# Optimization experiments

Hardware: AMD Instinct MI355X
Metric: run time of the kernel (lower is better)

Reference implementation:

```python
"""One layer of a bidirectional hybrid encoder trunk (Hymba-style parallel head groups).

Layer (pre-RMSNorm everywhere, shared residual stream):
  x = x + 1/2 * SwiGLU_1(RMSNorm(x))                      # macaron first half-step FFN
  h = RMSNorm(x); P = h @ W_in                            # ONE combined projection
  P -> [A: q,k,v for 8 dilated-attention heads | B: q,k,v for 8 differential heads]
  A: QK-norm + partial rotary, LongNet mixture of dilated sliding windows
     (128,1),(512,4),(2048,16), centred, keys gathered by stride,
     per-pattern outputs combined by their softmax denominators
  B: QK-norm + partial rotary, differential attention softmax(Q1K1) - lam*softmax(Q2K2)
  per-head output RMS norms, concat over head groups, ONE output projection W_out
  x = x + mix
  x = x + 1/2 * SwiGLU_2(RMSNorm(x))                      # macaron second half-step FFN

Input x: (BATCH, SEQ, D_MODEL) float32. Output: (BATCH, SEQ, D_MODEL).
"""
import jax, jax.numpy as jnp
from jax import lax
import numpy as np

D_MODEL = 2048
BATCH = 2
SEQ = 4096
DEPTH = 1

HEAD_DIM = 128
MIX_WIDTH = D_MODEL
A_WIDTH = MIX_WIDTH // 2
B_WIDTH = MIX_WIDTH - A_WIDTH
A_HEADS = A_WIDTH // HEAD_DIM
B_SUB_DIM = HEAD_DIM // 2
B_HEADS = B_WIDTH // (2 * B_SUB_DIM)
B_VDIM = 2 * B_SUB_DIM
IN_WIDTH = 3 * A_WIDTH + 3 * B_WIDTH
D_FF = 5632
ROPE_THETA = 500000.0
ROPE_FRACTION = 4
DILATED_PATTERNS = ((128, 1), (512, 4), (2048, 16))
Q_BLOCK = 128
EPS = 1e-6


def rms_norm(x, g):
    x32 = x.astype(jnp.float32)
    y = x32 * lax.rsqrt(jnp.mean(x32 * x32, axis=-1, keepdims=True) + EPS)
    return (y * g.astype(jnp.float32)).astype(x.dtype)


def swiglu_ffn(x, g, w_in, w_out):
    h = rms_norm(x, g)
    gate, up = jnp.split(h @ w_in, 2, axis=-1)
    return (jax.nn.silu(gate) * up) @ w_out


def partial_rope(x):
    S, hd = x.shape[1], x.shape[-1]
    rd = hd // ROPE_FRACTION
    half = rd // 2
    inv = ROPE_THETA ** (-jnp.arange(0, rd, 2, dtype=jnp.float32) / rd)
    ang = jnp.arange(S, dtype=jnp.float32)[:, None] * inv[None, :]
    bshape = (S,) + (1,) * (x.ndim - 3) + (half,)
    cos = jnp.cos(ang).reshape(bshape).astype(x.dtype)
    sin = jnp.sin(ang).reshape(bshape).astype(x.dtype)
    x1, x2, xp = x[..., :half], x[..., half:rd], x[..., rd:]
    return jnp.concatenate([x1 * cos - x2 * sin, x2 * cos + x1 * sin, xp], axis=-1)


def dilated_offsets():
    offs = []
    for window, dil in DILATED_PATTERNS:
        half = window // (2 * dil)
        offs.append(dil * jnp.arange(-half, half + 1, dtype=jnp.int32))
    return offs


def dilated_mixture_attention(q, k, v):
    B, H, S, hd = q.shape
    scale = hd ** -0.5
    offsets = dilated_offsets()

    def block(i):
        start = i * Q_BLOCK
        qb = lax.dynamic_slice_in_dim(q, start, Q_BLOCK, axis=2)
        pos = start + jnp.arange(Q_BLOCK, dtype=jnp.int32)
        outs, lses = [], []
        for offs in offsets:
            kpos = pos[:, None] + offs[None, :]
            valid = (kpos >= 0) & (kpos < S)
            idx = jnp.clip(kpos, 0, S - 1)
            kg = k[:, :, idx]
            vg = v[:, :, idx]
            s = jnp.einsum('bhqd,bhqkd->bhqk', qb, kg).astype(jnp.float32) * scale
            s = jnp.where(valid[None, None], s, -jnp.inf)
            lse = jax.nn.logsumexp(s, axis=-1)
            p = jnp.exp(s - lse[..., None])
            outs.append(jnp.einsum('bhqk,bhqkd->bhqd', p.astype(v.dtype), vg))
            lses.append(lse)
        o = jnp.stack(outs, axis=3)
        w = jax.nn.softmax(jnp.stack(lses, axis=-1), axis=-1)
        return jnp.einsum('bhqg,bhqgd->bhqd', w.astype(v.dtype), o)

    out = lax.map(block, jnp.arange(S // Q_BLOCK))
    return out.transpose(1, 2, 0, 3, 4).reshape(B, H, S, hd)


def differential_attention(q, k, v, lam):
    B, H, S = q.shape[:3]
    scale = q.shape[-1] ** -0.5

    def block(i):
        qb = lax.dynamic_slice_in_dim(q, i * Q_BLOCK, Q_BLOCK, axis=2)
        s = jnp.einsum('bhqcd,bhkcd->bhcqk', qb, k).astype(jnp.float32) * scale
        p = jax.nn.softmax(s, axis=-1)
        a = p[:, :, 0] - lam * p[:, :, 1]
        return jnp.einsum('bhqk,bhkd->bhqd', a.astype(v.dtype), v)

    out = lax.map(block, jnp.arange(S // Q_BLOCK))
    return out.transpose(1, 2, 0, 3, 4).reshape(B, H, S, v.shape[-1])


def hybrid_layer(x, layer_idx, ffn1_norm, ffn1_w_in, ffn1_w_out, mix_norm, w_in,
                 a_q_norm, a_k_norm, b_q_norm, b_k_norm,
                 lambda_q1, lambda_k1, lambda_q2, lambda_k2,
                 a_out_norm, b_out_norm, w_out, ffn2_norm, ffn2_w_in, ffn2_w_out):
    B, S, _ = x.shape
    x = x + 0.5 * swiglu_ffn(x, ffn1_norm, ffn1_w_in, ffn1_w_out)

    h = rms_norm(x, mix_norm)
    proj = h @ w_in
    a_q, a_k, a_v, b_q, b_k, b_v = jnp.split(
        proj, np.cumsum([A_WIDTH] * 3 + [B_WIDTH] * 2).tolist(), axis=-1)

    a_q = partial_rope(rms_norm(a_q.reshape(B, S, A_HEADS, HEAD_DIM), a_q_norm))
    a_k = partial_rope(rms_norm(a_k.reshape(B, S, A_HEADS, HEAD_DIM), a_k_norm))
    a_v = a_v.reshape(B, S, A_HEADS, HEAD_DIM)
    a_o = dilated_mixture_attention(a_q.transpose(0, 2, 1, 3), a_k.transpose(0, 2, 1, 3),
                                    a_v.transpose(0, 2, 1, 3))
    a_o = rms_norm(a_o, a_out_norm)

    b_q = partial_rope(rms_norm(b_q.reshape(B, S, B_HEADS, 2, B_SUB_DIM), b_q_norm))
    b_k = partial_rope(rms_norm(b_k.reshape(B, S, B_HEADS, 2, B_SUB_DIM), b_k_norm))
    b_v = b_v.reshape(B, S, B_HEADS, B_VDIM)
    lambda_init = 0.8 - 0.6 * float(np.exp(-0.3 * layer_idx))
    lam = (jnp.exp(jnp.sum(lambda_q1.astype(jnp.float32) * lambda_k1.astype(jnp.float32)))
           - jnp.exp(jnp.sum(lambda_q2.astype(jnp.float32) * lambda_k2.astype(jnp.float32)))
           + lambda_init)
    b_o = differential_attention(b_q.transpose(0, 2, 1, 3, 4), b_k.transpose(0, 2, 1, 3, 4),
                                 b_v.transpose(0, 2, 1, 3), lam)
    b_o = rms_norm(b_o, b_out_norm) * (1.0 - lambda_init)

    mixed = jnp.concatenate([a_o.transpose(0, 2, 1, 3).reshape(B, S, A_WIDTH),
                             b_o.transpose(0, 2, 1, 3).reshape(B, S, B_WIDTH)], axis=-1)
    x = x + mixed @ w_out

    x = x + 0.5 * swiglu_ffn(x, ffn2_norm, ffn2_w_in, ffn2_w_out)
    return x


def setup_inputs(seed: int = 0) -> dict:
    key = jax.random.key(seed)
    ks = jax.random.split(key, 20)
    f32 = jnp.float32

    def nrm(k, shape, scale):
        return jax.random.normal(k, shape, f32) * scale

    def gain(k, shape):
        return 1.0 + 0.02 * jax.random.normal(k, shape, f32)

    return {
        "x": jax.random.normal(ks[0], (BATCH, SEQ, D_MODEL), f32),
        "ffn1_norm": gain(ks[1], (DEPTH, D_MODEL)),
        "ffn1_w_in": nrm(ks[2], (DEPTH, D_MODEL, 2 * D_FF), D_MODEL ** -0.5),
        "ffn1_w_out": nrm(ks[3], (DEPTH, D_FF, D_MODEL), D_FF ** -0.5),
        "mix_norm": gain(ks[4], (DEPTH, D_MODEL)),
        "w_in": nrm(ks[5], (DEPTH, D_MODEL, IN_WIDTH), D_MODEL ** -0.5),
        "a_q_norm": gain(ks[6], (DEPTH, HEAD_DIM)),
        "a_k_norm": gain(ks[7], (DEPTH, HEAD_DIM)),
        "b_q_norm": gain(ks[8], (DEPTH, B_SUB_DIM)),
        "b_k_norm": gain(ks[9], (DEPTH, B_SUB_DIM)),
        "lambda_q1": nrm(ks[10], (DEPTH, B_SUB_DIM), 0.1),
        "lambda_k1": nrm(ks[11], (DEPTH, B_SUB_DIM), 0.1),
        "lambda_q2": nrm(ks[12], (DEPTH, B_SUB_DIM), 0.1),
        "lambda_k2": nrm(ks[13], (DEPTH, B_SUB_DIM), 0.1),
        "a_out_norm": gain(ks[14], (DEPTH, HEAD_DIM)),
        "b_out_norm": gain(ks[15], (DEPTH, B_VDIM)),
        "w_out": nrm(ks[16], (DEPTH, MIX_WIDTH, D_MODEL), MIX_WIDTH ** -0.5),
        "ffn2_norm": gain(ks[17], (DEPTH, D_MODEL)),
        "ffn2_w_in": nrm(ks[18], (DEPTH, D_MODEL, 2 * D_FF), D_MODEL ** -0.5),
        "ffn2_w_out": nrm(ks[19], (DEPTH, D_FF, D_MODEL), D_FF ** -0.5),
    }


def reference(x, ffn1_norm, ffn1_w_in, ffn1_w_out, mix_norm, w_in,
              a_q_norm, a_k_norm, b_q_norm, b_k_norm,
              lambda_q1, lambda_k1, lambda_q2, lambda_k2,
              a_out_norm, b_out_norm, w_out, ffn2_norm, ffn2_w_in, ffn2_w_out):
    for l in range(DEPTH):
        x = hybrid_layer(x, l, ffn1_norm[l], ffn1_w_in[l], ffn1_w_out[l], mix_norm[l], w_in[l],
                         a_q_norm[l], a_k_norm[l], b_q_norm[l], b_k_norm[l],
                         lambda_q1[l], lambda_k1[l], lambda_q2[l], lambda_k2[l],
                         a_out_norm[l], b_out_norm[l], w_out[l],
                         ffn2_norm[l], ffn2_w_in[l], ffn2_w_out[l])
    return x
```

## Files before the change

### kernel.hip

```cpp
#include <hip/hip_runtime.h>
#include <hip/hip_cooperative_groups.h>
#include <cstdio>
#include <cstdint>
#include <cmath>
namespace cg = cooperative_groups;
namespace pg8 {
#define PG8_LAS __attribute__((address_space(3)))
typedef unsigned short bf16_t;
typedef short bf16x8 __attribute__((ext_vector_type(8)));
typedef float f32x4 __attribute__((ext_vector_type(4)));
typedef unsigned u32x4 __attribute__((ext_vector_type(4)));
constexpr int BM = 256, BK = 64, HALF = 128, HTB = HALF * BK * 2  , STAGE_BYTES = 8 * HTB, NXCD = 8, WGM = 8;

__host__ __device__ __forceinline__ int lds_byte(int r, int c) { const int st = (r >> 4) * 2 + (c >> 5), rr = r & 15, cc = c & 31, ob = rr * 64 + cc * 2; return st * 1024 + (ob ^ (((ob >> 9) & 1) << 5)); }
__host__ __device__ __forceinline__ void stage_rc(int b, int& R, int& C) { const int st = b / 1024, sb = b % 1024, swz = sb ^ (((sb >> 9) & 1) << 5); R = (st >> 1) * 16 + swz / 64; C = (st & 1) * 32 + (swz % 64) / 2; }
__host__ __device__ __forceinline__ int perm32(int rho) { const int n = rho >> 4, i = rho & 15; return 8 * (i >> 2) + 4 * n + (i & 3); }

struct Unit { int pm, pn; };
struct Gemm { const bf16_t* A; const bf16_t* Bt; int M, N, K; };

struct StaticOrder {
    int nM, nN, nwg, G, c;
    __host__ __device__ void init(int M, int N, int G_, int c_) { nM = M / BM; nN = N / BM; nwg = nM * nN; G = G_; c = c_; }
    __host__ __device__ bool next(int i, Unit& u) const {
// ... 94 lines not shown
            for (int ai = 0; ai < 2; ++ai)
#pragma unroll
                for (int m = 0; m < 4; ++m)
#pragma unroll
                    for (int bj = 0; bj < 2; ++bj) {
                        const f32x4 a = acc[ai][bj][m][0], b = acc[ai][bj][m][1];
                        float s = ((a[0] * a[0] + a[1] * a[1]) + (a[2] * a[2] + a[3] * a[3])) + ((b[0] * b[0] + b[1] * b[1]) + (b[2] * b[2] + b[3] * b[3]));
                        s += __shfl_xor(s, 16); s += __shfl_xor(s, 32);
                        if (fq == 0) xch[((ai * HALF + wr * 64 + m * 16 + fr) * 2 + bj) * 4 + wc] = s;
                    }
            asm volatile("s_waitcnt lgkmcnt(0)" ::: "memory"); __builtin_amdgcn_s_barrier(); asm volatile("" ::: "memory");
            const float* gptr = gtab + (region < 2 ? region : region - 1) * 128;
            const int dbase = isA ? wc * 32 : (wc & 1) * 32;
            f32x4 gv[2]; gv[0] = *(const f32x4*)(gptr + dbase + 4 * fq); gv[1] = *(const f32x4*)(gptr + dbase + 16 + 4 * fq);
            const float qs = region == 0 ? (0.08838834764831845f * 1.4426950408889634f) : (region == 3 ? (0.125f * 1.4426950408889634f) : 1.0f);
#pragma unroll
            for (int ai = 0; ai < 2; ++ai)
#pragma unroll
                for (int m = 0; m < 4; ++m) {
                    const int rl = ai * HALF + wr * 64 + m * 16 + fr; const int spos = (u.pm * BM + rl) & 4095;
#pragma unroll
                    for (int bj = 0; bj < 2; ++bj) {
                        const f32x4 p = *(const PG8_LAS f32x4*)(xch + (rl * 2 + bj) * 4);
                        float rn;
                        if (isA) rn = __builtin_amdgcn_rsqf(((p[0] + p[1]) + (p[2] + p[3])) * (1.0f / 128.0f) + 1e-6f);
                        else rn = __builtin_amdgcn_rsqf(((wc < 2) ? (p[0] + p[1]) : (p[2] + p[3])) * (1.0f / 64.0f) + 1e-6f);
                        f32x4 v0 = acc[ai][bj][m][0] * rn * gv[0], v1 = acc[ai][bj][m][1] * rn * gv[1];
                        if (isA) {
                            if (wc == 0) {
                                const f32x4 cs = *(const f32x4*)(ropeA + spos * 16 + 4 * fq), sn = *(const f32x4*)(ropeA + 4096 * 16 + spos * 16 + 4 * fq);
                                const f32x4 x1 = v0, x2 = v1; v0 = x1 * cs - x2 * sn; v1 = x2 * cs + x1 * sn;
                            }
                        } else {
                            if ((wc & 1) == 0) {
                                const f32x4 cs = *(const f32x4*)(ropeB + spos * 8 + 4 * (fq & 1)), sn = *(const f32x4*)(ropeB + 4096 * 8 + spos * 8 + 4 * (fq & 1));
                                f32x4 pt; pt[0] = __shfl_xor(v0[0], 32); pt[1] = __shfl_xor(v0[1], 32); pt[2] = __shfl_xor(v0[2], 32); pt[3] = __shfl_xor(v0[3], 32);
                                v0 = (fq < 2) ? (v0 * cs - pt * sn) : (v0 * cs + pt * sn);
                            }
                        }
                        acc[ai][bj][m][0] = v0 * qs; acc[ai][bj][m][1] = v1 * qs;
                    }
                }
        }
        const int col0 = u.pn * BM + wc * 32 + 4 * fq;
#pragma unroll
        for (int ai = 0; ai < 2; ++ai)
#pragma unroll
            for (int m = 0; m < 4; ++m) { bf16_t* rowp = O + (size_t)(row0 + ai * HALF + m * 16) * 6144 + col0;
#pragma unroll
                for (int bj = 0; bj < 2; ++bj)
#pragma unroll
                    for (int n = 0; n < 2; ++n) { const f32x4 v = acc[ai][bj][m][n]; u32x2 w; w.x = cvt_pk_bf16(v[0], v[1]); w.y = cvt_pk_bf16(v[2], v[3]); *(u32x2*)(rowp + bj * HALF + n * 16) = w; } }
    }
};
template <class Epi, class Sched, bool ALIGN_EPI = false, bool SP2 = false>
__device__ __forceinline__ void gemm_phase(PG8_LAS unsigned char* lds, const Gemm g, const Sched& S, const Epi& E) {
    const int tid = threadIdx.x, wid = __builtin_amdgcn_readfirstlane(tid >> 6), lane = tid & 63, wr = wid >> 2, wc = wid & 3, fr = lane & 15, fq = lane >> 4;
    const int K = g.K, nt = K / BK;
    unsigned voffA[2], voffB[2];
#pragma unroll
    for (int i = 0; i < 2; ++i) { int R, C; stage_rc(tid * 16 + i * 8192, R, C); const int Rb = Epi::PERM ? ((R & ~31) + perm32(R & 31)) : R;
        voffA[i] = (unsigned)(R * K + C) * 2u; voffB[i] = (unsigned)(Rb * K + C) * 2u; }
    const size_t kstep = (size_t)(BK * 2);
    const size_t hstep = (size_t)HALF * K * 2;
    const size_t tstep = 2 * hstep;
    const unsigned ldsw = (unsigned)wid * 1024u;
    const int aoff = lds_byte(wr * 64 + fr, fq * 8), boff = lds_byte(wc * 32 + fr, fq * 8);
#define PG8_SA(b, h) (((b) * 2 + (h)) * HTB)
#define PG8_SB(b, h) ((4 + (b) * 2 + (h)) * HTB)
#define PG8_STAGE(bufoff, gbase, voff) do { _Pragma("unroll") for (int _i = 0; _i < 2; ++_i) \
        __builtin_amdgcn_global_load_lds((const unsigned*)((const char*)(gbase) + (voff)[_i]), (PG8_LAS unsigned*)(lds + (bufoff) + ldsw + _i * 8192), 16, 0, 0); } while (0)
#define PG8_LDA(dst, b, h) do { _Pragma("unroll") for (int m = 0; m < 4; ++m) _Pragma("unroll") for (int k = 0; k < 2; ++k) dst[m][k] = *(const PG8_LAS bf16x8*)(lds + PG8_SA(b, h) + aoff + m * 2048 + k * 1024); } while (0)
#define PG8_LDB(dst, b, h) do { _Pragma("unroll") for (int n = 0; n < 2; ++n) _Pragma("unroll") for (int k = 0; k < 2; ++k) dst[n][k] = *(const PG8_LAS bf16x8*)(lds + PG8_SB(b, h) + boff + n * 2048 + k * 1024); } while (0)
#define PG8_MMA(ai, bj, At, Bt) do { __builtin_amdgcn_s_setprio(1); _Pragma("unroll") for (int m = 0; m < 4; ++m) _Pragma("unroll") for (int n = 0; n < 2; ++n) _Pragma("unroll") for (int k = 0; k < 2; ++k) \
        acc[ai][bj][m][n] = __builtin_amdgcn_mfma_f32_16x16x32_bf16(Bt[n][k], At[m][k], acc[ai][bj][m][n], 0, 0, 0); __builtin_amdgcn_s_setprio(0); } while (0)
#define PG8_WAIT_V(n) asm volatile("s_waitcnt vmcnt(" #n ")" ::: "memory")
#define PG8_WAIT_L(n) asm volatile("s_waitcnt lgkmcnt(" #n ")" ::: "memory")
#define PG8_BAR __builtin_amdgcn_s_barrier()
#define PG8_SCHED __builtin_amdgcn_sched_barrier(0)
    Unit cur, nxt; int ui = 0;
    if (!S.next(0, cur)) return;
    f32x4 acc[2][2][4][2];
#pragma unroll
    for (int a = 0; a < 2; ++a)
#pragma unroll
        for (int b = 0; b < 2; ++b)
#pragma unroll
            for (int m = 0; m < 4; ++m)
#pragma unroll
                for (int n = 0; n < 2; ++n) acc[a][b][m][n] = (f32x4){0.f, 0.f, 0.f, 0.f};
    bf16x8 At[4][2], B0[2][2], B1[2][2];
    const char* cA = (const char*)g.A + (size_t)cur.pm * tstep; const char* cB = (const char*)g.Bt + (size_t)cur.pn * tstep;
    S.a_ready(cur);
    if constexpr (SP2) {
        PG8_STAGE(PG8_SB(0, 0), cB, voffB); PG8_STAGE(PG8_SB(0, 1), cB + hstep, voffB); PG8_STAGE(PG8_SA(0, 0), cA, voffA); PG8_STAGE(PG8_SA(0, 1), cA + hstep, voffA);
        if (wr == 1) PG8_BAR;
        PG8_WAIT_V(2); PG8_BAR;
        PG8_STAGE(PG8_SB(1, 0), cB + kstep, voffB); PG8_STAGE(PG8_SA(1, 0), cA + kstep, voffA); PG8_STAGE(PG8_SB(1, 1), cB + hstep + kstep, voffB);
        PG8_WAIT_V(6); PG8_BAR;
    } else {
        PG8_STAGE(PG8_SB(0, 0), cB, voffB); PG8_STAGE(PG8_SA(0, 0), cA, voffA); PG8_STAGE(PG8_SB(0, 1), cB + hstep, voffB); PG8_STAGE(PG8_SA(0, 1), cA + hstep, voffA);
        if (wr == 1) PG8_BAR;
        PG8_WAIT_V(4); PG8_BAR;
        PG8_STAGE(PG8_SB(1, 0), cB + kstep, voffB); PG8_STAGE(PG8_SA(1, 0), cA + kstep, voffA); PG8_STAGE(PG8_SB(1, 1), cB + hstep + kstep, voffB);
        PG8_WAIT_V(6); PG8_BAR;
    }
    for (;;) {
        const bool has_next = S.next(ui + 1, nxt);
        const char* nA = has_next ? (const char*)g.A + (size_t)nxt.pm * tstep : cA; const char* nB = has_next ? (const char*)g.Bt + (size_t)nxt.pn * tstep : cB;
        for (int t = 0; t < nt; t += 2) {
            const bool last = (t == nt - 2);
            const char* a1 = cA + (size_t)(t + 1) * kstep;
            const char* a2 = last ? nA : cA + (size_t)(t + 2) * kstep; const char* b2 = last ? nB : cB + (size_t)(t + 2) * kstep;
            const char* a3 = a2 + kstep; const char* b3 = b2 + kstep;
            if (last && has_next) S.a_ready(nxt);
            if constexpr (SP2) {
            PG8_LDB(B0, 0, 0); PG8_LDB(B1, 0, 1); PG8_SCHED; PG8_LDA(At, 0, 0); PG8_STAGE(PG8_SA(1, 1), a1 + hstep, voffA);
            PG8_WAIT_V(8); PG8_WAIT_L(0); PG8_BAR; PG8_MMA(0, 0, At, B0); PG8_MMA(0, 1, At, B1); PG8_BAR; PG8_SCHED;
            PG8_LDA(At, 0, 1); PG8_STAGE(PG8_SB(0, 0), b2, voffB); PG8_STAGE(PG8_SB(0, 1), b2 + hstep, voffB); PG8_STAGE(PG8_SA(0, 0), a2, voffA);
            PG8_WAIT_V(8); PG8_WAIT_L(0); PG8_BAR; PG8_MMA(1, 0, At, B0); PG8_MMA(1, 1, At, B1); PG8_BAR; PG8_SCHED;
            PG8_LDB(B0, 1, 0); PG8_LDB(B1, 1, 1); PG8_SCHED; PG8_LDA(At, 1, 0); PG8_STAGE(PG8_SA(0, 1), a2 + hstep, voffA);
            PG8_WAIT_V(8); PG8_WAIT_L(0); PG8_BAR; PG8_MMA(0, 0, At, B0); PG8_MMA(0, 1, At, B1); PG8_BAR; PG8_SCHED;
            PG8_LDA(At, 1, 1); PG8_STAGE(PG8_SB(1, 0), b3, voffB); PG8_STAGE(PG8_SB(1, 1), b3 + hstep, voffB); PG8_STAGE(PG8_SA(1, 0), a3, voffA);
            PG8_WAIT_V(8); PG8_WAIT_L(0); PG8_BAR; PG8_MMA(1, 0, At, B0); PG8_MMA(1, 1, At, B1); PG8_BAR; PG8_SCHED;
            } else {
            PG8_LDB(B0, 0, 0); PG8_SCHED; PG8_LDA(At, 0, 0); PG8_STAGE(PG8_SA(1, 1), a1 + hstep, voffA);
            PG8_WAIT_L(8); PG8_BAR; PG8_WAIT_L(0); PG8_MMA(0, 0, At, B0); PG8_BAR; PG8_SCHED;
            PG8_LDB(B1, 0, 1); PG8_STAGE(PG8_SB(0, 0), b2, voffB);
            PG8_BAR; PG8_WAIT_L(0); PG8_MMA(0, 1, At, B1); PG8_BAR;
            PG8_LDA(At, 0, 1); PG8_STAGE(PG8_SA(0, 0), a2, voffA);
            PG8_BAR; PG8_WAIT_L(0); PG8_MMA(1, 0, At, B0); PG8_BAR; PG8_SCHED;
            PG8_STAGE(PG8_SB(0, 1), b2 + hstep, voffB);
            PG8_WAIT_V(6); PG8_BAR; PG8_MMA(1, 1, At, B1); PG8_BAR;
            PG8_LDB(B0, 1, 0); PG8_SCHED; PG8_LDA(At, 1, 0); PG8_STAGE(PG8_SA(0, 1), a2 + hstep, voffA);
            PG8_WAIT_L(8); PG8_BAR; PG8_WAIT_L(0); PG8_MMA(0, 0, At, B0); PG8_BAR; PG8_SCHED;
            PG8_LDB(B1, 1, 1); PG8_STAGE(PG8_SB(1, 0), b3, voffB);
            PG8_BAR; PG8_WAIT_L(0); PG8_MMA(0, 1, At, B1); PG8_BAR;
            PG8_LDA(At, 1, 1); PG8_STAGE(PG8_SA(1, 0), a3, voffA);
            PG8_BAR; PG8_WAIT_L(0); PG8_MMA(1, 0, At, B0); PG8_BAR; PG8_SCHED;
            PG8_STAGE(PG8_SB(1, 1), b3 + hstep, voffB);
            PG8_WAIT_V(6); PG8_BAR; PG8_MMA(1, 1, At, B1); PG8_BAR;
            }
        }
        if constexpr (ALIGN_EPI) { if (wr == 0) PG8_BAR; }
        if constexpr (!Epi::AFTER_DRAIN) { E(acc, cur, wr, wc, fr, fq); S.done(cur); }
        if (!has_next) break;
#pragma unroll
        for (int a = 0; a < 2; ++a)
#pragma unroll
            for (int b = 0; b < 2; ++b)
#pragma unroll
                for (int m = 0; m < 4; ++m)
#pragma unroll
                    for (int n = 0; n < 2; ++n) acc[a][b][m][n] = (f32x4){0.f, 0.f, 0.f, 0.f};
        cur = nxt; cA = nA; cB = nB; ++ui;
        if constexpr (ALIGN_EPI) { if (wr == 1) PG8_BAR; }
    }
    PG8_WAIT_V(0);
    if constexpr (!ALIGN_EPI) { if (wr == 0) PG8_BAR; }
    PG8_BAR;
    if constexpr (Epi::AFTER_DRAIN) { E.fused(acc, cur, wr, wc, fr, fq, lds, wid, lane); S.done(cur); }
#undef PG8_SA
#undef PG8_SB
#undef PG8_STAGE
#undef PG8_LDA
#undef PG8_LDB
#undef PG8_MMA
#undef PG8_WAIT_V
#undef PG8_WAIT_L
#undef PG8_BAR
#undef PG8_SCHED
}
}

namespace att {
#define LAS __attribute__((address_space(3)))
typedef unsigned short bf16_t;
typedef short bf16x8 __attribute__((ext_vector_type(8)));
typedef short s16x4 __attribute__((ext_vector_type(4)));
typedef short v4i16_t __attribute__((ext_vector_type(4)));
typedef float f32x16 __attribute__((ext_vector_type(16)));
typedef float f32x4 __attribute__((ext_vector_type(4)));
typedef unsigned u32x4 __attribute__((ext_vector_type(4)));
typedef unsigned u32x2 __attribute__((ext_vector_type(2)));
typedef float f32x2_t __attribute__((ext_vector_type(2))); typedef __bf16 bf16x2_t __attribute__((ext_vector_type(2)));
constexpr int SEQ = 4096, INW = 6144, DMODEL = 2048;
constexpr int KP = 272, VP = 320;
constexpr int DIFF_TILE = 64 * KP + 64 * VP;
constexpr int DIL_WAVE = 32 * KP + 32 * VP;
__device__ __forceinline__ unsigned cvtpk(float lo, float hi) { f32x2_t v = {lo, hi}; bf16x2_t b = __builtin_convertvector(v, bf16x2_t); return __builtin_bit_cast(unsigned, b); }
__device__ __forceinline__ int crow(int r, int hi) { return (r & 3) + 8 * (r >> 2) + 4 * hi; }
__device__ __forceinline__ s16x4 vtr(const LAS char* p) { return __builtin_bit_cast(s16x4, __builtin_amdgcn_ds_read_tr16_b64_v4i16((LAS v4i16_t*)p)); }
__device__ __forceinline__ bf16x8 packp(const f32x16& p, int s) {
    u32x4 w; w.x = cvtpk(p[8 * s], p[8 * s + 1]); w.y = cvtpk(p[8 * s + 2], p[8 * s + 3]); w.z = cvtpk(p[8 * s + 4], p[8 * s + 5]); w.w = cvtpk(p[8 * s + 6], p[8 * s + 7]);
    return __builtin_bit_cast(bf16x8, w);
}
#define MFMA32(a, b, c) __builtin_amdgcn_mfma_f32_32x32x16_bf16((a), (b), (c), 0, 0, 0)

__device__ __forceinline__ void diff_unit(LAS char* lds, const bf16_t* QKV, bf16_t* MIX, int b, int h, int qblk, float lam, float negM, const float* g_bout, int tid, int wid, int lane) {
    const int c = wid >> 2, r32 = lane & 31, hh = lane >> 5, cb = (lane >> 4) & 1, q_ = (lane & 15) >> 2, p_ = lane & 3;
    const size_t rowbase = (size_t)b * SEQ; const int q0 = qblk * 128 + (wid & 3) * 32;
    bf16x8 qf[4];
    { const bf16_t* qp = QKV + (rowbase + q0 + r32) * INW + 3072 + h * 128 + c * 64 + 8 * hh;
#pragma unroll
      for (int ks = 0; ks < 4; ++ks) qf[ks] = *(const bf16x8*)(qp + 16 * ks); }
    const int srow = tid >> 4, sch = tid & 15;
    const bf16_t* kg = QKV + (rowbase + srow) * INW + 4096 + h * 128 + sch * 8;
    const bf16_t* vg = kg + 1024;
    LAS char* kst = lds + srow * KP + sch * 16; LAS char* vst = lds + 64 * KP + srow * VP + sch * 16;
    f32x16 o[4];
#pragma unroll
    for (int i = 0; i < 4; ++i)
#pragma unroll
        for (int r = 0; r < 16; ++r) o[i][r] = 0.f;
    float lsum = 0.f;
    f32x16 negm;
#pragma unroll
    for (int r = 0; r < 16; ++r) negm[r] = negM;
    u32x4 kr0, kr1, vr0, vr1;
    kr0 = *(const u32x4*)(kg); kr1 = *(const u32x4*)(kg + (size_t)32 * INW); vr0 = *(const u32x4*)(vg); vr1 = *(const u32x4*)(vg + (size_t)32 * INW);
    *(LAS u32x4*)(kst) = kr0; *(LAS u32x4*)(kst + 32 * KP) = kr1; *(LAS u32x4*)(vst) = vr0; *(LAS u32x4*)(vst + 32 * VP) = vr1;
    __syncthreads();
    const int NT = SEQ / 64;
    const LAS char* kread = lds + r32 * KP + (c * 64 + 8 * hh) * 2;
    const LAS char* vread = lds + 64 * KP + (4 * hh + q_) * VP + (16 * cb + 4 * p_) * 2;
    for (int t = 0; t < NT; ++t) {
        const int cur = (t & 1) * DIFF_TILE, nxt = DIFF_TILE - cur;
        if (t + 1 < NT) { const size_t go = (size_t)(t + 1) * 64 * INW;
            kr0 = *(const u32x4*)(kg + go); kr1 = *(const u32x4*)(kg + go + (size_t)32 * INW); vr0 = *(const u32x4*)(vg + go); vr1 = *(const u32x4*)(vg + go + (size_t)32 * INW); }
        f32x16 p0 = negm, p1 = negm;
#pragma unroll
        for (int ks = 0; ks < 4; ++ks) {
            const bf16x8 k0 = *(const LAS bf16x8*)(kread + cur + ks * 32), k1 = *(const LAS bf16x8*)(kread + cur + 32 * KP + ks * 32);
            p0 = MFMA32(k0, qf[ks], p0); p1 = MFMA32(k1, qf[ks], p1);
        }
        float sa = 0.f, sb = 0.f;
#pragma unroll
        for (int r = 0; r < 16; ++r) { p0[r] = __builtin_amdgcn_exp2f(p0[r]); p1[r] = __builtin_amdgcn_exp2f(p1[r]); sa += p0[r]; sb += p1[r]; }
        lsum += sa + sb;
        bf16x8 pf[4]; pf[0] = packp(p0, 0); pf[1] = packp(p0, 1); pf[2] = packp(p1, 0); pf[3] = packp(p1, 1);
#pragma unroll
        for (int kst4 = 0; kst4 < 4; ++kst4)
#pragma unroll
            for (int db = 0; db < 4; ++db) {
                const LAS char* a = vread + cur + kst4 * 16 * VP + db * 64;
                const s16x4 lo = vtr(a), hi = vtr(a + 8 * VP);
                const bf16x8 vf = __builtin_shufflevector(lo, hi, 0, 1, 2, 3, 4, 5, 6, 7);
                o[db] = MFMA32(vf, pf[kst4], o[db]);
            }
        if (t + 1 < NT) { *(LAS u32x4*)(kst + nxt) = kr0; *(LAS u32x4*)(kst + nxt + 32 * KP) = kr1; *(LAS u32x4*)(vst + nxt) = vr0; *(LAS u32x4*)(vst + nxt + 32 * VP) = vr1; }
        __syncthreads();
    }
    lsum += __shfl_xor(lsum, 32);
    float inv = 1.0f / lsum; if (c == 1) inv *= lam;
    LAS float* X = (LAS float*)lds + (wid & 3) * 4096;
    if (c == 1) {
#pragma unroll
        for (int db = 0; db < 4; ++db)
#pragma unroll
            for (int r = 0; r < 16; ++r) X[(db * 32 + crow(r, hh)) * 32 + r32] = o[db][r] * inv;
    }
    __syncthreads();
    if (c == 0) {
        float ss = 0.f;
#pragma unroll
        for (int db = 0; db < 4; ++db)
#pragma unroll
            for (int r = 0; r < 16; ++r) { const float v = o[db][r] * inv - X[(db * 32 + crow(r, hh)) * 32 + r32]; o[db][r] = v; ss += v * v; }
        ss += __shfl_xor(ss, 32);
        const float rn = __builtin_amdgcn_rsqf(ss * (1.0f / 128.0f) + 1e-6f) * 0.8f;
        bf16_t* op = MIX + (rowbase + q0 + r32) * DMODEL + 1024 + h * 128;
#pragma unroll
        for (int db = 0; db < 4; ++db)
#pragma unroll
            for (int g4 = 0; g4 < 4; ++g4) { const int d0 = db * 32 + 8 * g4 + 4 * hh; const f32x4 gg = *(const f32x4*)(g_bout + d0);
                u32x2 w; w.x = cvtpk(o[db][4 * g4] * rn * gg[0], o[db][4 * g4 + 1] * rn * gg[1]); w.y = cvtpk(o[db][4 * g4 + 2] * rn * gg[2], o[db][4 * g4 + 3] * rn * gg[3]);
                *(u32x2*)(op + d0) = w; }
    }
    __syncthreads();
}

__device__ __forceinline__ void dil_unit(LAS char* wl, const bf16_t* QKV, bf16_t* MIX, int b, int h, int r16, int ib, float negM, const float* g_aout, int lane) {
    const int r32 = lane & 31, hh = lane >> 5, cb = (lane >> 4) & 1, q_ = (lane & 15) >> 2, p_ = lane & 3;
    const size_t rowbase = (size_t)b * SEQ;
    const int tq = r16 + 16 * (32 * ib + r32);
    bf16x8 qf[8];
    { const bf16_t* qp = QKV + (rowbase + tq) * INW + h * 128 + 8 * hh;
#pragma unroll
      for (int ks = 0; ks < 8; ++ks) qf[ks] = *(const bf16x8*)(qp + 16 * ks); }
    f32x16 o[4];
#pragma unroll
    for (int i = 0; i < 4; ++i)
#pragma unroll
        for (int r = 0; r < 16; ++r) o[i][r] = 0.f;
    float lsum = 0.f;
    f32x16 negm;
#pragma unroll
    for (int r = 0; r < 16; ++r) negm[r] = negM;
    const int lrow = lane >> 4, lch = lane & 15;
    const bf16_t* kvg = QKV + rowbase * INW + 1024 + h * 128 + lch * 8;
    LAS char* kst = wl + lrow * KP + lch * 16; LAS char* vst = wl + 32 * KP + lrow * VP + lch * 16;
    const LAS char* kread = wl + r32 * KP + 8 * hh * 2;
    const LAS char* vread = wl + 32 * KP + (4 * hh + q_) * VP + (16 * cb + 4 * p_) * 2;
    for (int pat = 0; pat < 3; ++pat) {
        const int sh = 4 - 2 * pat, dil = 1 << sh, sq = 16 >> sh;
        const int rc = r16 & (dil - 1), base_q = (r16 >> sh) + sq * 32 * ib, nkb = (SEQ >> sh) >> 5;
        const int qi = base_q + sq * r32;
        int lo_i = base_q - 64; if (lo_i < 0) lo_i = 0; const int kb_lo = lo_i >> 5;
        int kb_hi = (base_q + 31 * sq + 64) >> 5; if (kb_hi > nkb - 1) kb_hi = nkb - 1;
        for (int kb = kb_lo; kb <= kb_hi; ++kb) {
            u32x4 kr[8], vr[8];
#pragma unroll
            for (int i = 0; i < 8; ++i) { const int tok = rc + ((32 * kb + lrow + 4 * i) << sh); const bf16_t* gp = kvg + (size_t)tok * INW; kr[i] = *(const u32x4*)gp; vr[i] = *(const u32x4*)(gp + 1024); }
#pragma unroll
            for (int i = 0; i < 8; ++i) { *(LAS u32x4*)(kst + 4 * i * KP) = kr[i]; *(LAS u32x4*)(vst + 4 * i * VP) = vr[i]; }
            __builtin_amdgcn_fence(__ATOMIC_RELEASE, "wavefront"); __builtin_amdgcn_wave_barrier(); __builtin_amdgcn_fence(__ATOMIC_ACQUIRE, "wavefront");
            f32x16 p = negm;
#pragma unroll
            for (int ks = 0; ks < 8; ++ks) { const bf16x8 kf = *(const LAS bf16x8*)(kread + ks * 32); p = MFMA32(kf, qf[ks], p); }
            float sa = 0.f;
#pragma unroll
            for (int r = 0; r < 16; ++r) { const int dl = 32 * kb + crow(r, hh) - qi; const float e = __builtin_amdgcn_exp2f(p[r]); const float pv = (dl <= 64 && dl >= -64) ? e : 0.f; p[r] = pv; sa += pv; }
            lsum += sa;
            bf16x8 pf[2]; pf[0] = packp(p, 0); pf[1] = packp(p, 1);
#pragma unroll
            for (int s = 0; s < 2; ++s)
#pragma unroll
                for (int db = 0; db < 4; ++db) {
                    const LAS char* a = vread + s * 16 * VP + db * 64;
                    const s16x4 lo = vtr(a), hi = vtr(a + 8 * VP);
                    const bf16x8 vf = __builtin_shufflevector(lo, hi, 0, 1, 2, 3, 4, 5, 6, 7);
                    o[db] = MFMA32(vf, pf[s], o[db]);
                }
            __builtin_amdgcn_fence(__ATOMIC_RELEASE, "wavefront"); __builtin_amdgcn_wave_barrier(); __builtin_amdgcn_fence(__ATOMIC_ACQUIRE, "wavefront");
        }
    }
    lsum += __shfl_xor(lsum, 32);
    const float inv = 1.0f / lsum; float ss = 0.f;
#pragma unroll
    for (int db = 0; db < 4; ++db)
#pragma unroll
        for (int r = 0; r < 16; ++r) { const float v = o[db][r] * inv; o[db][r] = v; ss += v * v; }
    ss += __shfl_xor(ss, 32);
    const float rn = __builtin_amdgcn_rsqf(ss * (1.0f / 128.0f) + 1e-6f);
    bf16_t* op = MIX + (rowbase + tq) * DMODEL + h * 128;
#pragma unroll
    for (int db = 0; db < 4; ++db)
#pragma unroll
        for (int g4 = 0; g4 < 4; ++g4) { const int d0 = db * 32 + 8 * g4 + 4 * hh; const f32x4 gg = *(const f32x4*)(g_aout + d0);
            u32x2 w; w.x = cvtpk(o[db][4 * g4] * rn * gg[0], o[db][4 * g4 + 1] * rn * gg[1]); w.y = cvtpk(o[db][4 * g4 + 2] * rn * gg[2], o[db][4 * g4 + 3] * rn * gg[3]);
            *(u32x2*)(op + d0) = w; }
}
}

constexpr int NWAVES = 8;
constexpr int DM = 2048, NBATCH = 2, SEQ = 4096, MROWS = NBATCH * SEQ, DFF = 5632, INW = 6144;
constexpr size_t MiB = 1u << 20;
constexpr size_t WS_CTL = 0;
constexpr size_t OFF_GTAB = 1 * MiB - 4096;
constexpr size_t OFF_RS1 = 0, OFF_RS2 = 32768, OFF_ROPEA = 65536, OFF_ROPEB = OFF_ROPEA + 2 * 4096 * 16 * 4;
constexpr size_t WS_W1A = 1 * MiB, WS_W1B = WS_W1A + 44 * MiB, WS_WIN = WS_W1B + 22 * MiB, WS_WOUT = WS_WIN + 24 * MiB, WS_W2A = WS_WOUT + 8 * MiB, WS_W2B = WS_W2A + 44 * MiB;
constexpr size_t WS_XN = WS_W2B + 22 * MiB;
constexpr size_t WS_ACT = WS_XN + 32 * MiB;
constexpr size_t WS_MIX = WS_ACT + 96 * MiB;
constexpr size_t WS_END = WS_MIX + 32 * MiB;
constexpr int LDS_BYTES = 155648;
constexpr int XCH_OFF = 131072;
static_assert(att::DIL_WAVE * 8 <= LDS_BYTES && 2 * att::DIFF_TILE <= LDS_BYTES && XCH_OFF + 8192 <= LDS_BYTES, "LDS map");

#define LAS __attribute__((address_space(3)))
typedef unsigned short bf16;
typedef unsigned v4u __attribute__((ext_vector_type(4)));
typedef unsigned v2u __attribute__((ext_vector_type(2)));
typedef float f32x4 __attribute__((ext_vector_type(4)));
__device__ __forceinline__ unsigned f2bf(float f) { unsigned u = __builtin_bit_cast(unsigned, f); return (u + 0x7fffu + ((u >> 16) & 1u)) >> 16; }
__device__ __forceinline__ unsigned pk2(float lo, float hi) { return f2bf(lo) | (f2bf(hi) << 16); }
__device__ __forceinline__ float wave_sum(float v) {
#pragma unroll
    for (int o = 1; o < 64; o <<= 1) v += __shfl_xor(v, o);
    return v;
}
__device__ __forceinline__ float wave_max(float v) {
#pragma unroll
    for (int o = 1; o < 64; o <<= 1) v = fmaxf(v, __shfl_xor(v, o));
    return v;
}
template <bool GLU> __device__ __forceinline__ void p0_transpose_item(const float* W, int K, int N, bf16* WT, LAS float* scr, int item, int lane) {
    const int nblk = N / 32, kb = item / nblk, nb = item % nblk, k0 = 64 * kb, n0 = 32 * nb;
    int r0 = n0;
    if (GLU) { const int half = N / 2; r0 = n0 < half ? (n0 >> 7) * 256 + (n0 & 127) : ((n0 - half) >> 7) * 256 + 128 + ((n0 - half) & 127); }
#pragma unroll 8
    for (int i = 0; i < 32; ++i) { const int kk = 2 * i + (lane >> 5); scr[kk * 33 + (lane & 31)] = W[(size_t)(k0 + kk) * N + n0 + (lane & 31)]; }
    asm volatile("s_waitcnt lgkmcnt(0)" ::: "memory");
    const int c = lane & 7;
#pragma unroll
    for (int j = 0; j < 4; ++j) { const int n = (lane >> 3) + 8 * j; const LAS float* s = scr + (8 * c) * 33 + n;
        v4u o; o.x = pk2(s[0 * 33], s[1 * 33]); o.y = pk2(s[2 * 33], s[3 * 33]); o.z = pk2(s[4 * 33], s[5 * 33]); o.w = pk2(s[6 * 33], s[7 * 33]);
        *(v4u*)(WT + (size_t)(r0 + n) * K + k0 + 8 * c) = o; }
    asm volatile("s_waitcnt lgkmcnt(0)" ::: "memory");
}

struct Args {
    const float* in[20]; float* out; unsigned char* ws;
    float invA[16]; float invB[8];
};

__global__ void __launch_bounds__(NWAVES * 64) hybrid_fwd(Args args) {
    extern __shared__ __attribute__((aligned(16))) unsigned char lds_raw[];
    cg::grid_group grid = cg::this_grid();
    LAS unsigned char* lds = (LAS unsigned char*)lds_raw;
    const int tid = threadIdx.x, lane = tid & 63, wid = __builtin_amdgcn_readfirstlane(tid >> 6);
    const int G = gridDim.x, bx = blockIdx.x;
    unsigned char* ws = args.ws;
    const float* x = args.in[0];
    float* out = args.out;
    float* rowss1 = (float*)(ws + OFF_RS1); float* rowss2 = (float*)(ws + OFF_RS2);
    float* gtab = (float*)(ws + OFF_GTAB); float* ropeA = (float*)(ws + OFF_ROPEA); float* ropeB = (float*)(ws + OFF_ROPEB);
    bf16* W1A = (bf16*)(ws + WS_W1A); bf16* W1B = (bf16*)(ws + WS_W1B); bf16* WIN = (bf16*)(ws + WS_WIN); bf16* WOUT = (bf16*)(ws + WS_WOUT);
    bf16* W2A = (bf16*)(ws + WS_W2A); bf16* W2B = (bf16*)(ws + WS_W2B);
    bf16* XN = (bf16*)(ws + WS_XN); bf16* ACT = (bf16*)(ws + WS_ACT); bf16* QKV = (bf16*)(ws + WS_ACT); bf16* MIX = (bf16*)(ws + WS_MIX);

    {
        LAS float* scr = (LAS float*)(lds + wid * 16384);
        const int gw = bx * NWAVES + wid, NGW = G * NWAVES;
        constexpr int I_FA = (DM / 64) * (2 * DFF / 32), I_FB = (DFF / 64) * (DM / 32), I_IN = (DM / 64) * (INW / 32), I_OUT = (DM / 64) * (DM / 32);
        constexpr int NITEMS = 2 * I_FA + 2 * I_FB + I_IN + I_OUT;
        for (int it = gw; it < NITEMS; it += NGW) {
            int r = it;
            if (r < I_FA) { p0_transpose_item<true>(args.in[2], DM, 2 * DFF, W1A, scr, r, lane); continue; } r -= I_FA;
            if (r < I_FA) { p0_transpose_item<true>(args.in[18], DM, 2 * DFF, W2A, scr, r, lane); continue; } r -= I_FA;
            if (r < I_FB) { p0_transpose_item<false>(args.in[3], DFF, DM, W1B, scr, r, lane); continue; } r -= I_FB;
            if (r < I_FB) { p0_transpose_item<false>(args.in[19], DFF, DM, W2B, scr, r, lane); continue; } r -= I_FB;
            if (r < I_IN) { p0_transpose_item<false>(args.in[5], DM, INW, WIN, scr, r, lane); continue; } r -= I_IN;
            p0_transpose_item<false>(args.in[16], DM, DM, WOUT, scr, r, lane);
        }
        const float* g1 = args.in[1];
        for (int m = gw; m < MROWS; m += NGW) {
            const f32x4* xr = (const f32x4*)(x + (size_t)m * DM) + lane; f32x4 v[8]; float s = 0.f;
#pragma unroll
            for (int j = 0; j < 8; ++j) { v[j] = xr[64 * j]; s += (v[j][0] * v[j][0] + v[j][1] * v[j][1]) + (v[j][2] * v[j][2] + v[j][3] * v[j][3]); }
            const float rstd = 1.0f / sqrtf(wave_sum(s) * (1.0f / DM) + 1e-6f);
            v2u* o8 = (v2u*)(XN + (size_t)m * DM) + lane;
#pragma unroll
            for (int j = 0; j < 8; ++j) { const f32x4 g = *((const f32x4*)g1 + lane + 64 * j); v2u w; w.x = pk2(v[j][0] * rstd * g[0], v[j][1] * rstd * g[1]); w.y = pk2(v[j][2] * rstd * g[2], v[j][3] * rstd * g[3]); o8[64 * j] = w; }
        }
        const int gt = bx * (NWAVES * 64) + tid, NGT = G * NWAVES * 64;
        for (int i = gt; i < 2 * MROWS; i += NGT) rowss1[i] = 0.f;
        if (gt < 512) { const int t = gt >> 7, d = gt & 127; gtab[gt] = t == 0 ? args.in[6][d] : (t == 1 ? args.in[7][d] : (t == 2 ? args.in[8][d & 63] : args.in[9][d & 63])); }
        for (int i = gt; i < 4096 * 24; i += NGT) {
            const int s = i / 24, k = i % 24; const float inv = k < 16 ? args.invA[k] : args.invB[k - 16];
            const float ang = (float)s * inv; double rev = (double)ang * 0.15915494309189535; rev -= floor(rev);
            const float cs = __builtin_amdgcn_cosf((float)rev), sn = __builtin_amdgcn_sinf((float)rev);
            if (k < 16) { ropeA[s * 16 + k] = cs; ropeA[4096 * 16 + s * 16 + k] = sn; } else { ropeB[s * 8 + k - 16] = cs; ropeB[4096 * 8 + s * 8 + k - 16] = sn; }
        }
    }
    grid.sync();

    { pg8::Gemm g{XN, W1A, MROWS, 2 * DFF, DM}; pg8::StaticOrder S; S.init(MROWS, 2 * DFF, G, bx);
      pg8::EpiSwiGLU E{ACT, DFF, nullptr};
      pg8::gemm_phase<pg8::EpiSwiGLU, pg8::StaticOrder, true, true>(lds, g, S, E); }
    grid.sync();
    { pg8::Gemm g{ACT, W1B, MROWS, DM, DFF}; pg8::StaticOrder S; S.init(MROWS, DM, G, bx);
      pg8::EpiResid<true> E{x, out, 0.5f, XN, args.in[4], rowss1};
      pg8::gemm_phase<pg8::EpiResid<true>, pg8::StaticOrder, true, true>(lds, g, S, E); }
    grid.sync();
    { pg8::Gemm g{XN, WIN, MROWS, INW, DM}; pg8::StaticOrder S; S.init(MROWS, INW, G, bx);
      pg8::EpiQKV E{QKV, rowss1, gtab, ropeA, ropeB, (LAS float*)(lds + XCH_OFF)};
      pg8::gemm_phase<pg8::EpiQKV, pg8::StaticOrder, true, true>(lds, g, S, E); }
    grid.sync();
    {
        const float L2E = 1.4426950408889634f;
        float gq = fmaxf(fabsf(args.in[6][lane]), fabsf(args.in[6][lane + 64])), gk = fmaxf(fabsf(args.in[7][lane]), fabsf(args.in[7][lane + 64]));
        const float negMA = -1.02f * 11.313708498984761f * wave_max(gq) * wave_max(gk) * L2E;
        const float negMB = -1.02f * 8.0f * wave_max(fabsf(args.in[8][lane])) * wave_max(fabsf(args.in[9][lane])) * L2E;
        const float lam = __expf(wave_sum(args.in[10][lane] * args.in[11][lane])) - __expf(wave_sum(args.in[12][lane] * args.in[13][lane])) + 0.2f;
        for (int u = bx; u < 512; u += G) {
            const int bh = u >> 5, qblk = u & 31;
            att::diff_unit((LAS char*)lds, QKV, MIX, bh >> 3, bh & 7, qblk, lam, negMB, args.in[15], tid, wid, lane);
        }
        for (int wu = bx * NWAVES + wid; wu < 2048; wu += G * NWAVES) {
            const int ib = wu & 7, r16 = (wu >> 3) & 15, h = (wu >> 7) & 7, b = wu >> 10;
            att::dil_unit((LAS char*)lds + wid * att::DIL_WAVE, QKV, MIX, b, h, r16, ib, negMA, args.in[14], lane);
        }
    }
    grid.sync();
    { pg8::Gemm g{MIX, WOUT, MROWS, DM, DM}; pg8::StaticOrder S; S.init(MROWS, DM, G, bx);
      pg8::EpiResid<true> E{out, out, 1.0f, XN, args.in[17], rowss2};
      pg8::gemm_phase<pg8::EpiResid<true>, pg8::StaticOrder, true, true>(lds, g, S, E); }
    grid.sync();
    { pg8::Gemm g{XN, W2A, MROWS, 2 * DFF, DM}; pg8::StaticOrder S; S.init(MROWS, 2 * DFF, G, bx);
      pg8::EpiSwiGLU E{ACT, DFF, rowss2};
      pg8::gemm_phase<pg8::EpiSwiGLU, pg8::StaticOrder, true, true>(lds, g, S, E); }
    grid.sync();
    { pg8::Gemm g{ACT, W2B, MROWS, DM, DFF}; pg8::StaticOrder S; S.init(MROWS, DM, G, bx);
      pg8::EpiResid<false> E{out, out, 0.5f, nullptr, nullptr, nullptr};
      pg8::gemm_phase<pg8::EpiResid<false>, pg8::StaticOrder, true, true>(lds, g, S, E); }
}

extern "C" void kernel_launch(void* const* d_in, const int* in_sizes, int n_in, void* d_out, int out_size, void* d_ws, size_t ws_size, hipStream_t stream) {
    static int grid = 0;
    if (grid == 0) {
        if (n_in != 20 || in_sizes[0] != MROWS * DM || out_size != MROWS * DM || ws_size < WS_END) {
            fprintf(stderr, "kernel_launch: unexpected shapes (n_in %d, in0 %d, out %d, ws %zu < %zu)\n", n_in, n_in > 0 ? in_sizes[0] : -1, out_size, ws_size, (size_t)WS_END); grid = -1; return; }
        int dev = 0, cus = 0, per_cu = 0;
        (void)hipGetDevice(&dev); (void)hipDeviceGetAttribute(&cus, hipDeviceAttributeMultiprocessorCount, dev);
        if (hipFuncSetAttribute((const void*)hybrid_fwd, hipFuncAttributeMaxDynamicSharedMemorySize, LDS_BYTES) != hipSuccess) { fprintf(stderr, "kernel_launch: hipFuncSetAttribute failed\n"); grid = -1; return; }
        if (hipOccupancyMaxActiveBlocksPerMultiprocessor(&per_cu, (const void*)hybrid_fwd, NWAVES * 64, LDS_BYTES) != hipSuccess || per_cu < 1) { fprintf(stderr, "kernel_launch: occupancy query says %d\n", per_cu); per_cu = 1; }
        (void)hipGetLastError();
        grid = cus * per_cu;
    }
    if (grid < 0) return;
    Args a{};
    for (int i = 0; i < 20; ++i) a.in[i] = (const float*)d_in[i];
    a.out = (float*)d_out; a.ws = (unsigned char*)d_ws;
    for (int i = 0; i < 16; ++i) a.invA[i] = (float)pow(500000.0, -(double)i / 16.0);
    for (int i = 0; i < 8; ++i) a.invB[i] = (float)pow(500000.0, -(double)i / 8.0);
    void* kargs[] = {&a};
    hipError_t e = hipLaunchCooperativeKernel((const void*)hybrid_fwd, dim3(grid), dim3(NWAVES * 64), kargs, LDS_BYTES, stream);
    if (e != hipSuccess) fprintf(stderr, "kernel_launch: cooperative launch failed: %s (grid %d)\n", hipGetErrorString(e), grid);
}
```

Measured before the change: 1.775 ms.

## Prefetch dilated K/V blocks, vectorize weight transpose, overlap transposes with FFN1 GEMM tail

The dilated-attention loop now issues the global K/V loads for the next key block, including across pattern boundaries, before running the MFMA work on the current block, so load latency can hide behind compute. The weight-transpose prologue loads with vectorized nontemporal float4 reads. Only the FFN1 input weight is transposed before the first GEMM. The remaining weight transposes run on workgroups that would otherwise sit idle in the first GEMM's last tile round. This adds register pressure from the prefetch buffers and relies on the idle-block count being large enough to absorb the transpose work. It also adds REP_* macros for repeat-timing experiments, which default to 1.

```diff
diff --git a/kernel.hip b/kernel.hip
--- a/kernel.hip
+++ b/kernel.hip
@@ -420,39 +420,47 @@
     LAS char* kst = wl + lrow * KP + lch * 16; LAS char* vst = wl + 32 * KP + lrow * VP + lch * 16;
     const LAS char* kread = wl + r32 * KP + 8 * hh * 2;
     const LAS char* vread = wl + 32 * KP + (4 * hh + q_) * VP + (16 * cb + 4 * p_) * 2;
-    for (int pat = 0; pat < 3; ++pat) {
-        const int sh = 4 - 2 * pat, dil = 1 << sh, sq = 16 >> sh;
-        const int rc = r16 & (dil - 1), base_q = (r16 >> sh) + sq * 32 * ib, nkb = (SEQ >> sh) >> 5;
-        const int qi = base_q + sq * r32;
-        int lo_i = base_q - 64; if (lo_i < 0) lo_i = 0; const int kb_lo = lo_i >> 5;
-        int kb_hi = (base_q + 31 * sq + 64) >> 5; if (kb_hi > nkb - 1) kb_hi = nkb - 1;
-        for (int kb = kb_lo; kb <= kb_hi; ++kb) {
-            u32x4 kr[8], vr[8];
-#pragma unroll
-            for (int i = 0; i < 8; ++i) { const int tok = rc + ((32 * kb + lrow + 4 * i) << sh); const bf16_t* gp = kvg + (size_t)tok * INW; kr[i] = *(const u32x4*)gp; vr[i] = *(const u32x4*)(gp + 1024); }
-#pragma unroll
-            for (int i = 0; i < 8; ++i) { *(LAS u32x4*)(kst + 4 * i * KP) = kr[i]; *(LAS u32x4*)(vst + 4 * i * VP) = vr[i]; }
-            __builtin_amdgcn_fence(__ATOMIC_RELEASE, "wavefront"); __builtin_amdgcn_wave_barrier(); __builtin_amdgcn_fence(__ATOMIC_ACQUIRE, "wavefront");
-            f32x16 p = negm;
-#pragma unroll
-            for (int ks = 0; ks < 8; ++ks) { const bf16x8 kf = *(const LAS bf16x8*)(kread + ks * 32); p = MFMA32(kf, qf[ks], p); }
-            float sa = 0.f;
-#pragma unroll
-            for (int r = 0; r < 16; ++r) { const int dl = 32 * kb + crow(r, hh) - qi; const float e = __builtin_amdgcn_exp2f(p[r]); const float pv = (dl <= 64 && dl >= -64) ? e : 0.f; p[r] = pv; sa += pv; }
-            lsum += sa;
-            bf16x8 pf[2]; pf[0] = packp(p, 0); pf[1] = packp(p, 1);
-#pragma unroll
-            for (int s = 0; s < 2; ++s)
-#pragma unroll
-                for (int db = 0; db < 4; ++db) {
-                    const LAS char* a = vread + s * 16 * VP + db * 64;
-                    const s16x4 lo = vtr(a), hi = vtr(a + 8 * VP);
-                    const bf16x8 vf = __builtin_shufflevector(lo, hi, 0, 1, 2, 3, 4, 5, 6, 7);
-                    o[db] = MFMA32(vf, pf[s], o[db]);
-                }
-            __builtin_amdgcn_fence(__ATOMIC_RELEASE, "wavefront"); __builtin_amdgcn_wave_barrier(); __builtin_amdgcn_fence(__ATOMIC_ACQUIRE, "wavefront");
-        }
-    }
+    int klo0, khi0, klo1, khi1, klo2, khi2;
+    { const int bq = 32 * ib;               int lo_i = bq - 64; if (lo_i < 0) lo_i = 0; klo0 = lo_i >> 5; khi0 = (bq + 31 + 64) >> 5;      if (khi0 > 7) khi0 = 7; }
+    { const int bq = (r16 >> 2) + 128 * ib; int lo_i = bq - 64; if (lo_i < 0) lo_i = 0; klo1 = lo_i >> 5; khi1 = (bq + 31 * 4 + 64) >> 5;  if (khi1 > 31) khi1 = 31; }
+    { const int bq = r16 + 512 * ib;        int lo_i = bq - 64; if (lo_i < 0) lo_i = 0; klo2 = lo_i >> 5; khi2 = (bq + 31 * 16 + 64) >> 5; if (khi2 > 127) khi2 = 127; }
+    int pat = 0, kb = klo0;
+    u32x4 kr[8], vr[8];
+#define DIL_LOAD(PAT, KB) do { const int sh_ = 4 - 2 * (PAT); const int rc_ = r16 & ((1 << sh_) - 1); \
+        _Pragma("unroll") for (int i = 0; i < 8; ++i) { const int tok = rc_ + ((32 * (KB) + lrow + 4 * i) << sh_); const bf16_t* gp = kvg + (size_t)tok * INW; kr[i] = *(const u32x4*)gp; vr[i] = *(const u32x4*)(gp + 1024); } } while (0)
+    DIL_LOAD(pat, kb);
+    for (;;) {
+#pragma unroll
+        for (int i = 0; i < 8; ++i) { *(LAS u32x4*)(kst + 4 * i * KP) = kr[i]; *(LAS u32x4*)(vst + 4 * i * VP) = vr[i]; }
+        __builtin_amdgcn_fence(__ATOMIC_RELEASE, "wavefront"); __builtin_amdgcn_wave_barrier(); __builtin_amdgcn_fence(__ATOMIC_ACQUIRE, "wavefront");
+        const int cpat = pat, ckb = kb;
+        { const int hi_c = pat == 0 ? khi0 : (pat == 1 ? khi1 : khi2);
+          if (kb < hi_c) ++kb; else { ++pat; kb = pat == 1 ? klo1 : klo2; } }
+        const bool more = pat < 3;
+        if (more) DIL_LOAD(pat, kb);
+        const int sh = 4 - 2 * cpat, sq = 16 >> sh;
+        const int qi = (r16 >> sh) + sq * 32 * ib + sq * r32;
+        f32x16 p = negm;
+#pragma unroll
+        for (int ks = 0; ks < 8; ++ks) { const bf16x8 kf = *(const LAS bf16x8*)(kread + ks * 32); p = MFMA32(kf, qf[ks], p); }
+        float sa = 0.f;
+#pragma unroll
+        for (int r = 0; r < 16; ++r) { const int dl = 32 * ckb + crow(r, hh) - qi; const float e = __builtin_amdgcn_exp2f(p[r]); const float pv = (dl <= 64 && dl >= -64) ? e : 0.f; p[r] = pv; sa += pv; }
+        lsum += sa;
+        bf16x8 pf[2]; pf[0] = packp(p, 0); pf[1] = packp(p, 1);
+#pragma unroll
+        for (int s = 0; s < 2; ++s)
+#pragma unroll
+            for (int db = 0; db < 4; ++db) {
+                const LAS char* a = vread + s * 16 * VP + db * 64;
+                const s16x4 lo = vtr(a), hi = vtr(a + 8 * VP);
+                const bf16x8 vf = __builtin_shufflevector(lo, hi, 0, 1, 2, 3, 4, 5, 6, 7);
+                o[db] = MFMA32(vf, pf[s], o[db]);
+            }
+        __builtin_amdgcn_fence(__ATOMIC_RELEASE, "wavefront"); __builtin_amdgcn_wave_barrier(); __builtin_amdgcn_fence(__ATOMIC_ACQUIRE, "wavefront");
+        if (!more) break;
+    }
+#undef DIL_LOAD
     lsum += __shfl_xor(lsum, 32);
     const float inv = 1.0f / lsum; float ss = 0.f;
 #pragma unroll
@@ -507,8 +515,13 @@
     const int nblk = N / 32, kb = item / nblk, nb = item % nblk, k0 = 64 * kb, n0 = 32 * nb;
     int r0 = n0;
     if (GLU) { const int half = N / 2; r0 = n0 < half ? (n0 >> 7) * 256 + (n0 & 127) : ((n0 - half) >> 7) * 256 + 128 + ((n0 - half) & 127); }
-#pragma unroll 8
-    for (int i = 0; i < 32; ++i) { const int kk = 2 * i + (lane >> 5); scr[kk * 33 + (lane & 31)] = W[(size_t)(k0 + kk) * N + n0 + (lane & 31)]; }
+    const int rg = lane >> 3, c4 = lane & 7;
+    f32x4 v[8];
+    const float* src = W + (size_t)(k0 + rg) * N + n0 + 4 * c4;
+#pragma unroll
+    for (int i = 0; i < 8; ++i) v[i] = __builtin_nontemporal_load((const f32x4*)(src + (size_t)(8 * i) * N));
+#pragma unroll
+    for (int i = 0; i < 8; ++i) { LAS float* d = scr + (8 * i + rg) * 33 + 4 * c4; d[0] = v[i][0]; d[1] = v[i][1]; d[2] = v[i][2]; d[3] = v[i][3]; }
     asm volatile("s_waitcnt lgkmcnt(0)" ::: "memory");
     const int c = lane & 7;
 #pragma unroll
@@ -538,20 +551,20 @@
     bf16* W2A = (bf16*)(ws + WS_W2A); bf16* W2B = (bf16*)(ws + WS_W2B);
     bf16* XN = (bf16*)(ws + WS_XN); bf16* ACT = (bf16*)(ws + WS_ACT); bf16* QKV = (bf16*)(ws + WS_ACT); bf16* MIX = (bf16*)(ws + WS_MIX);
 
-    {
+#ifndef REP_P0
+#define REP_P0 1
+#endif
+#ifndef REP_DIFF
+#define REP_DIFF 1
+#endif
+#ifndef REP_DIL
+#define REP_DIL 1
+#endif
+    for (int rep = 0; rep < REP_P0; ++rep) {
         LAS float* scr = (LAS float*)(lds + wid * 16384);
         const int gw = bx * NWAVES + wid, NGW = G * NWAVES;
         constexpr int I_FA = (DM / 64) * (2 * DFF / 32), I_FB = (DFF / 64) * (DM / 32), I_IN = (DM / 64) * (INW / 32), I_OUT = (DM / 64) * (DM / 32);
-        constexpr int NITEMS = 2 * I_FA + 2 * I_FB + I_IN + I_OUT;
-        for (int it = gw; it < NITEMS; it += NGW) {
-            int r = it;
-            if (r < I_FA) { p0_transpose_item<true>(args.in[2], DM, 2 * DFF, W1A, scr, r, lane); continue; } r -= I_FA;
-            if (r < I_FA) { p0_transpose_item<true>(args.in[18], DM, 2 * DFF, W2A, scr, r, lane); continue; } r -= I_FA;
-            if (r < I_FB) { p0_transpose_item<false>(args.in[3], DFF, DM, W1B, scr, r, lane); continue; } r -= I_FB;
-            if (r < I_FB) { p0_transpose_item<false>(args.in[19], DFF, DM, W2B, scr, r, lane); continue; } r -= I_FB;
-            if (r < I_IN) { p0_transpose_item<false>(args.in[5], DM, INW, WIN, scr, r, lane); continue; } r -= I_IN;
-            p0_transpose_item<false>(args.in[16], DM, DM, WOUT, scr, r, lane);
-        }
+        for (int it = gw; it < I_FA; it += NGW) p0_transpose_item<true>(args.in[2], DM, 2 * DFF, W1A, scr, it, lane);
         const float* g1 = args.in[1];
         for (int m = gw; m < MROWS; m += NGW) {
             const f32x4* xr = (const f32x4*)(x + (size_t)m * DM) + lane; f32x4 v[8]; float s = 0.f;
@@ -577,6 +590,25 @@
     { pg8::Gemm g{XN, W1A, MROWS, 2 * DFF, DM}; pg8::StaticOrder S; S.init(MROWS, 2 * DFF, G, bx);
       pg8::EpiSwiGLU E{ACT, DFF, nullptr};
       pg8::gemm_phase<pg8::EpiSwiGLU, pg8::StaticOrder, true, true>(lds, g, S, E); }
+    {
+        constexpr int NU = (MROWS / 256) * (2 * DFF / 256);
+        const int rounds = (NU + G - 1) / G; int first_idle = NU - (rounds - 1) * G, nidle = G - first_idle;
+        if (nidle <= 0) { first_idle = 0; nidle = G; }
+        if (bx >= first_idle) {
+            LAS float* scr = (LAS float*)(lds + wid * 16384);
+            const int gw = (bx - first_idle) * NWAVES + wid, NGW = nidle * NWAVES;
+            constexpr int I_FA = (DM / 64) * (2 * DFF / 32), I_FB = (DFF / 64) * (DM / 32), I_IN = (DM / 64) * (INW / 32), I_OUT = (DM / 64) * (DM / 32);
+            constexpr int NITEMS = I_FA + 2 * I_FB + I_IN + I_OUT;
+            for (int it = gw; it < NITEMS; it += NGW) {
+                int r = it;
+                if (r < I_FB) { p0_transpose_item<false>(args.in[3], DFF, DM, W1B, scr, r, lane); continue; } r -= I_FB;
+                if (r < I_IN) { p0_transpose_item<false>(args.in[5], DM, INW, WIN, scr, r, lane); continue; } r -= I_IN;
+                if (r < I_OUT) { p0_transpose_item<false>(args.in[16], DM, DM, WOUT, scr, r, lane); continue; } r -= I_OUT;
+                if (r < I_FA) { p0_transpose_item<true>(args.in[18], DM, 2 * DFF, W2A, scr, r, lane); continue; } r -= I_FA;
+                p0_transpose_item<false>(args.in[19], DFF, DM, W2B, scr, r, lane);
+            }
+        }
+    }
     grid.sync();
     { pg8::Gemm g{ACT, W1B, MROWS, DM, DFF}; pg8::StaticOrder S; S.init(MROWS, DM, G, bx);
       pg8::EpiResid<true> E{x, out, 0.5f, XN, args.in[4], rowss1};
@@ -592,10 +624,12 @@
         const float negMA = -1.02f * 11.313708498984761f * wave_max(gq) * wave_max(gk) * L2E;
         const float negMB = -1.02f * 8.0f * wave_max(fabsf(args.in[8][lane])) * wave_max(fabsf(args.in[9][lane])) * L2E;
         const float lam = __expf(wave_sum(args.in[10][lane] * args.in[11][lane])) - __expf(wave_sum(args.in[12][lane] * args.in[13][lane])) + 0.2f;
+        for (int rep = 0; rep < REP_DIFF; ++rep)
         for (int u = bx; u < 512; u += G) {
             const int bh = u >> 5, qblk = u & 31;
             att::diff_unit((LAS char*)lds, QKV, MIX, bh >> 3, bh & 7, qblk, lam, negMB, args.in[15], tid, wid, lane);
         }
+        for (int rep = 0; rep < REP_DIL; ++rep)
         for (int wu = bx * NWAVES + wid; wu < 2048; wu += G * NWAVES) {
             const int ib = wu & 7, r16 = (wu >> 3) & 15, h = (wu >> 7) & 7, b = wu >> 10;
             att::dil_unit((LAS char*)lds + wid * att::DIL_WAVE, QKV, MIX, b, h, r16, ib, negMA, args.in[14], lane);
```

New measurement: 1.725 ms. 2.8% less time.
